# Kernel optimization log

Measured on AMD Instinct MI355X. Metric: run time of the kernel, lower is better.

The kernel has to match this reference:

```python
"""Hybrid streaming-encoder trunk: DEPTH layers of a single sandwich-normalised mixer sub-layer.

Each layer: h = RMSNorm(x); one combined input projection h @ w_in whose columns are split
among three parallel token-mixer branches (each also gets a SiLU gate path of its own width):
  A  multi-scale causal pooling mixer (PoolFormer style, windows 2/4/8/16, cumulative-sum form)
  B  differential attention (Diff-Transformer) with block-causal chunk mask and a shared
     T5 relative-position bias
  C  chunked spatial-gating MLP (gMLP) with lower-triangular 128x128 position mixing per group
Each branch is projected to D_MODEL, the three are merged by per-channel sigmoid gates computed
from h, then one output projection, RMSNorm (post), residual add.

Inputs:  x (BATCH, SEQ, D_MODEL) float32 plus per-layer parameters stacked over DEPTH and one
         relative-bias table shared by all layers.
Output:  (BATCH, SEQ, D_MODEL)
"""
import math
import jax, jax.numpy as jnp
from jax import lax

D_MODEL = 2048
BATCH = 2
SEQ = 4096
DEPTH = 4

CHUNK = 64
N_BRANCH = 3
BRANCH_W = 3 * D_MODEL // 8
D_IN = 9 * BRANCH_W
POOL_WINDOWS = (2, 4, 8, 16)
POOL_GROUPS = len(POOL_WINDOWS)
POOL_GW = BRANCH_W // POOL_GROUPS
DA_QK_DIM = 64
DA_V_DIM = 2 * DA_QK_DIM
DA_HEADS = BRANCH_W // DA_V_DIM
Q_BLOCK = 128
NUM_BUCKETS = 32
MAX_DISTANCE = 128
SGU_CHUNK = 128
SGU_GW = 128
SGU_GROUPS = BRANCH_W // SGU_GW
EPS = 1e-6
NEG_INF = -1e30


def rmsnorm(x, g):
    xf = x.astype(jnp.float32)
    y = xf * lax.rsqrt(jnp.mean(xf * xf, axis=-1, keepdims=True) + EPS)
    return (y * g.astype(jnp.float32)).astype(x.dtype)


def layernorm(x, g, b):
    xf = x.astype(jnp.float32)
    mu = jnp.mean(xf, axis=-1, keepdims=True)
    var = jnp.mean(jnp.square(xf - mu), axis=-1, keepdims=True)
    y = (xf - mu) * lax.rsqrt(var + EPS)
    return (y * g.astype(jnp.float32) + b.astype(jnp.float32)).astype(x.dtype)


def pool_mixer(xa, w, scale):
    """xa (B,S,BRANCH_W); per group g: trailing mean over POOL_WINDOWS[g] frames minus the frame."""
    B, S, _ = xa.shape
    xg = xa.reshape(B, S, POOL_GROUPS, POOL_GW).astype(jnp.float32)
    c = jnp.cumsum(xg, axis=1)
    c = jnp.concatenate([jnp.zeros_like(c[:, :1]), c], axis=1)
    t = jnp.arange(S)
    outs = []
    for g, wl in enumerate(POOL_WINDOWS):
        cg = c[:, :, g]
        upper = cg[:, 1:]
        lower = jnp.concatenate([jnp.zeros_like(cg[:, :wl - 1]), cg[:, :S + 1 - wl]], axis=1)
        count = jnp.minimum(t + 1, wl).astype(jnp.float32)[None, :, None]
        outs.append((upper - lower) / count - xg[:, :, g])
    pooled = jnp.stack(outs, axis=2).astype(xa.dtype)
    mixed = jnp.einsum('bsgc,gcd->bsgd', pooled, w)
    return mixed.reshape(B, S, BRANCH_W) * scale


def t5_bucket(rel):
    """Bidirectional T5 bucketing of rel = key_pos - query_pos."""
    half = NUM_BUCKETS // 2
    max_exact = half // 2
    n = jnp.abs(rel)
    nf = jnp.maximum(n, max_exact).astype(jnp.float32)
    large = max_exact + (jnp.log(nf / max_exact) / math.log(MAX_DISTANCE / max_exact)
                         * (half - max_exact)).astype(jnp.int32)
    large = jnp.minimum(large, half - 1)
    return jnp.where(rel > 0, half, 0) + jnp.where(n < max_exact, n, large)


def diff_attention(q, k, v, lam, subln_g, rel_bias, lambda_init):
    """q,k,v (B,S,BRANCH_W); returns (B,S,BRANCH_W)."""
    B, S, _ = q.shape
    q = q.reshape(B, S, DA_HEADS, 2, DA_QK_DIM)
    k = k.reshape(B, S, DA_HEADS, 2, DA_QK_DIM)
    v = v.reshape(B, S, DA_HEADS, DA_V_DIM)
    lamf = lam.astype(jnp.float32)
    lam_full = (jnp.exp(jnp.sum(lamf[0] * lamf[1])) - jnp.exp(jnp.sum(lamf[2] * lamf[3]))
                + lambda_init)
    n_blocks = S // Q_BLOCK
    qb = q.reshape(B, n_blocks, Q_BLOCK, DA_HEADS, 2, DA_QK_DIM).transpose(1, 0, 2, 3, 4, 5)
    k1, k2 = k[..., 0, :], k[..., 1, :]
    k_pos = jnp.arange(S)
    k_chunk = k_pos // CHUNK
    table = rel_bias.astype(jnp.float32)
    scale = DA_QK_DIM ** -0.5

    def block(args):
        qblk, bi = args
        q_pos = bi * Q_BLOCK + jnp.arange(Q_BLOCK)
        mask = k_chunk[None, :] <= (q_pos // CHUNK)[:, None]
        bias = table[t5_bucket(k_pos[None, :] - q_pos[:, None])]
        bias = bias.transpose(2, 0, 1)[None]
        s1 = jnp.einsum('bqhd,bkhd->bhqk', qblk[..., 0, :], k1).astype(jnp.float32) * scale + bias
        s2 = jnp.einsum('bqhd,bkhd->bhqk', qblk[..., 1, :], k2).astype(jnp.float32) * scale + bias
        p1 = jax.nn.softmax(jnp.where(mask, s1, NEG_INF), axis=-1)
        p2 = jax.nn.softmax(jnp.where(mask, s2, NEG_INF), axis=-1)
        attn = (p1 - lam_full * p2).astype(v.dtype)
        return jnp.einsum('bhqk,bkhd->bqhd', attn, v)

    o = lax.map(block, (qb, jnp.arange(n_blocks)))
    o = o.transpose(1, 0, 2, 3, 4).reshape(B, S, DA_HEADS, DA_V_DIM)
    o = rmsnorm(o, subln_g) * (1.0 - lambda_init)
    return o.reshape(B, S, BRANCH_W)


def spatial_gating(u, v, norm_g, norm_b, w_s, b_s):
    """u,v (B,S,BRANCH_W); v mixed over positions within 128-frame chunks, per channel group."""
    B, S, _ = u.shape
    v = layernorm(v, norm_g, norm_b)
    nc = S // SGU_CHUNK
    vc = v.reshape(B, nc, SGU_CHUNK, SGU_GROUPS, SGU_GW)
    w_m = w_s * jnp.tril(jnp.ones((SGU_CHUNK, SGU_CHUNK), w_s.dtype))
    mixed = jnp.einsum('gpq,bnqgc->bnpgc', w_m, vc) + b_s.T[None, None, :, :, None]
    return u * mixed.reshape(B, S, BRANCH_W)


def hybrid_layer(x, rel_bias, g_pre, w_in, w_gate, pool_w, pool_scale, lam, subln_g,
                 sgu_norm_g, sgu_norm_b, sgu_w, sgu_b, w_branch, w_out, g_post, lambda_init):
    B, S, D = x.shape
    h = rmsnorm(x, g_pre)
    proj = h @ w_in
    a_x, a_g, q, k, v, b_g, c_u, c_v, c_g = jnp.split(proj, 9, axis=-1)
    y_a = pool_mixer(a_x, pool_w, pool_scale) * jax.nn.silu(a_g)
    y_b = diff_attention(q, k, v, lam, subln_g, rel_bias, lambda_init) * jax.nn.silu(b_g)
    y_c = spatial_gating(jax.nn.gelu(c_u), jax.nn.gelu(c_v), sgu_norm_g, sgu_norm_b,
                         sgu_w, sgu_b) * jax.nn.silu(c_g)
    branches = jnp.stack([y_a, y_b, y_c], axis=2)
    up = jnp.einsum('bsnw,nwd->bsnd', branches, w_branch)
    gates = jax.nn.sigmoid(h @ w_gate).reshape(B, S, N_BRANCH, D)
    merged = jnp.sum(gates * up, axis=2)
    out = merged @ w_out
    return x + rmsnorm(out, g_post)


def setup_inputs(seed: int = 0) -> dict:
    key = jax.random.key(seed)
    ks = jax.random.split(key, 16)
    f32 = jnp.float32
    nrm = lambda k, shape, s: jax.random.normal(k, shape, f32) * s
    return {
        "x": nrm(ks[0], (BATCH, SEQ, D_MODEL), 1.0),
        "rel_bias": nrm(ks[1], (NUM_BUCKETS, DA_HEADS), 0.5),
        "g_pre": 1.0 + nrm(ks[2], (DEPTH, D_MODEL), 0.05),
        "w_in": nrm(ks[3], (DEPTH, D_MODEL, D_IN), D_MODEL ** -0.5),
        "w_gate": nrm(ks[4], (DEPTH, D_MODEL, N_BRANCH * D_MODEL), D_MODEL ** -0.5),
        "pool_w": nrm(ks[5], (DEPTH, POOL_GROUPS, POOL_GW, POOL_GW), POOL_GW ** -0.5),
        "pool_scale": 1.0 + nrm(ks[6], (DEPTH, BRANCH_W), 0.05),
        "lam": nrm(ks[7], (DEPTH, 4, DA_QK_DIM), 0.1),
        "subln_g": 1.0 + nrm(ks[8], (DEPTH, DA_V_DIM), 0.05),
        "sgu_norm_g": 1.0 + nrm(ks[9], (DEPTH, BRANCH_W), 0.05),
        "sgu_norm_b": nrm(ks[10], (DEPTH, BRANCH_W), 0.02),
        "sgu_w": nrm(ks[11], (DEPTH, SGU_GROUPS, SGU_CHUNK, SGU_CHUNK), SGU_CHUNK ** -0.5),
        "sgu_b": 1.0 + nrm(ks[12], (DEPTH, SGU_GROUPS, SGU_CHUNK), 0.02),
        "w_branch": nrm(ks[13], (DEPTH, N_BRANCH, BRANCH_W, D_MODEL), BRANCH_W ** -0.5),
        "w_out": nrm(ks[14], (DEPTH, D_MODEL, D_MODEL), D_MODEL ** -0.5),
        "g_post": 1.0 + nrm(ks[15], (DEPTH, D_MODEL), 0.05),
    }


def reference(x, rel_bias, g_pre, w_in, w_gate, pool_w, pool_scale, lam, subln_g,
              sgu_norm_g, sgu_norm_b, sgu_w, sgu_b, w_branch, w_out, g_post):
    for i in range(DEPTH):
        lambda_init = 0.8 - 0.6 * math.exp(-0.3 * i)
        x = hybrid_layer(x, rel_bias, g_pre[i], w_in[i], w_gate[i], pool_w[i], pool_scale[i],
                         lam[i], subln_g[i], sgu_norm_g[i], sgu_norm_b[i], sgu_w[i], sgu_b[i],
                         w_branch[i], w_out[i], g_post[i], lambda_init)
    return x
```

## Files before the change

### kernel.hip

```cpp
#include <hip/hip_runtime.h>
#include <hip/hip_cooperative_groups.h>
#include <cstdio>
#include <cstdint>
namespace cg = cooperative_groups;
namespace pg8 {
#define PG8_LAS __attribute__((address_space(3)))
typedef unsigned short bf16_t;
typedef short bf16x8 __attribute__((ext_vector_type(8)));
typedef float f32x4 __attribute__((ext_vector_type(4)));
typedef unsigned u32x4 __attribute__((ext_vector_type(4)));
constexpr int BM = 256, BK = 64, HALF = 128, HTB = HALF * BK * 2  , STAGE_BYTES = 8 * HTB, NXCD = 8, WGM = 8;

__host__ __device__ __forceinline__ int lds_byte(int r, int c) { const int st = (r >> 4) * 2 + (c >> 5), rr = r & 15, cc = c & 31, ob = rr * 64 + cc * 2; return st * 1024 + (ob ^ (((ob >> 9) & 1) << 5)); }
__host__ __device__ __forceinline__ void stage_rc(int b, int& R, int& C) { const int st = b / 1024, sb = b % 1024, swz = sb ^ (((sb >> 9) & 1) << 5); R = (st >> 1) * 16 + swz / 64; C = (st & 1) * 32 + (swz % 64) / 2; }
__host__ __device__ __forceinline__ int perm32(int rho) { const int n = rho >> 4, i = rho & 15; return 8 * (i >> 2) + 4 * n + (i & 3); }

struct Unit { int pm, pn; };
struct Gemm { const bf16_t* A; const bf16_t* Bt; int M, N, K; };

struct StaticOrder {
    int nM, nN, nwg, G, c;
    __host__ __device__ void init(int M, int N, int G_, int c_) { nM = M / BM; nN = N / BM; nwg = nM * nN; G = G_; c = c_; }
    __host__ __device__ bool next(int i, Unit& u) const {
        const long L = (long)i * G + c; if (L >= nwg) return false;
// ... 11 lines not shown
    const f32x2 av = __builtin_elementwise_abs(v), d = av * 0.2316418882f + 1.0f;
    f32x2 t; t.x = __builtin_amdgcn_rcpf(d.x); t.y = __builtin_amdgcn_rcpf(d.y);
    f32x2 q = t * 0.5307027145f + (-0.7265760135f); q = q * t + 0.7107068705f; q = q * t + (-0.142248368f); q = q * t + 0.127414796f; q = q * t;
    const f32x2 s = (v * v) * (-0.72134752044f);
    f32x2 e; e.x = __builtin_amdgcn_exp2f(s.x); e.y = __builtin_amdgcn_exp2f(s.y);
    const f32x2 m = v * (q * e), r = v - m;
    f32x2 o; o.x = v.x < 0.f ? m.x : r.x; o.y = v.y < 0.f ? m.y : r.y; return o;
}


__device__ __forceinline__ float bf_lo(unsigned u) { return __uint_as_float(u << 16); }
__device__ __forceinline__ float bf_hi(unsigned u) { return __uint_as_float(u & 0xffff0000u); }
__device__ __forceinline__ float act_sig(float x, float na, float nb, bool mulx) {
    const float z = x * (na + nb * x * x);
    const float s = __builtin_amdgcn_rcpf(1.0f + __builtin_amdgcn_exp2f(z));
    return mulx ? x * s : s;
}
constexpr int TOK = 8192, BRW = 768, NGATE = 6144, DMODEL = 2048;
struct EpiG1 {
    static constexpr bool PERM = true, AFTER_DRAIN = false;
    bf16_t* proj; bf16_t* gates;
    __device__ __forceinline__ void operator()(const f32x4 (&acc)[2][2][4][2], const Unit& u, int wr, int wc, int fr, int fq) const {
        const int row0 = u.pm * BM + wr * 64 + fr; const int pn = u.pn;
        bf16_t* base; int ldc, colt, act;
        if (pn < 27) { const int s = pn / 3; base = proj + (size_t)s * TOK * BRW; ldc = BRW; colt = (pn - 3 * s) * BM; act = (s == 1 || s == 5 || s == 8) ? 1 : ((s == 6 || s == 7) ? 2 : 0); }
        else { base = gates; ldc = NGATE; colt = (pn - 27) * BM; act = 3; }
        const int col0 = colt + wc * 32 + 8 * fq;
        if (act == 0) {
#pragma unroll
            for (int ai = 0; ai < 2; ++ai)
#pragma unroll
                for (int m = 0; m < 4; ++m) { bf16_t* rowp = base + (size_t)(row0 + ai * HALF + m * 16) * ldc + col0;
#pragma unroll
                    for (int bj = 0; bj < 2; ++bj) { const f32x4 v0 = acc[ai][bj][m][0], v1 = acc[ai][bj][m][1];
                        u32x4 w; w.x = cvt_pk_bf16(v0[0], v0[1]); w.y = cvt_pk_bf16(v0[2], v0[3]); w.z = cvt_pk_bf16(v1[0], v1[1]); w.w = cvt_pk_bf16(v1[2], v1[3]);
// ... 2 lines not shown
            const float L2E = 1.4426950408889634f;
            const float na = (act == 2) ? -L2E * 1.5957691216057308f : -L2E, nb = (act == 2) ? -L2E * 1.5957691216057308f * 0.044715f : 0.f; const bool mulx = (act != 3);
#pragma unroll
            for (int ai = 0; ai < 2; ++ai)
#pragma unroll
                for (int m = 0; m < 4; ++m) { bf16_t* rowp = base + (size_t)(row0 + ai * HALF + m * 16) * ldc + col0;
#pragma unroll
                    for (int bj = 0; bj < 2; ++bj) { const f32x4 v0 = acc[ai][bj][m][0], v1 = acc[ai][bj][m][1];
                        u32x4 w; w.x = cvt_pk_bf16(act_sig(v0[0], na, nb, mulx), act_sig(v0[1], na, nb, mulx)); w.y = cvt_pk_bf16(act_sig(v0[2], na, nb, mulx), act_sig(v0[3], na, nb, mulx));
                        w.z = cvt_pk_bf16(act_sig(v1[0], na, nb, mulx), act_sig(v1[1], na, nb, mulx)); w.w = cvt_pk_bf16(act_sig(v1[2], na, nb, mulx), act_sig(v1[3], na, nb, mulx));
                        *(u32x4*)(rowp + bj * HALF) = w; } }
        }
    }
};
struct EpiG2 {
    static constexpr bool PERM = true, AFTER_DRAIN = false;
    const bf16_t* gates; float* part; bf16_t* merged;
    __device__ __forceinline__ void operator()(const f32x4 (&acc)[2][2][4][2], const Unit& u, int wr, int wc, int fr, int fq) const {
        const int n = u.pm >> 5, pm = u.pm & 31, pn = u.pn & 7;
        const int row0 = pm * BM + wr * 64 + fr, col0 = pn * BM + wc * 32 + 8 * fq;
#pragma unroll
        for (int ai = 0; ai < 2; ++ai)
#pragma unroll
            for (int m = 0; m < 4; ++m) { const size_t r = (size_t)(row0 + ai * HALF + m * 16);
#pragma unroll
                for (int bj = 0; bj < 2; ++bj) { const int c = col0 + bj * HALF;
                    const u32x4 g = *(const u32x4*)(gates + r * NGATE + n * DMODEL + c);
                    f32x4 v0 = acc[ai][bj][m][0], v1 = acc[ai][bj][m][1];
                    v0[0] *= bf_lo(g.x); v0[1] *= bf_hi(g.x); v0[2] *= bf_lo(g.y); v0[3] *= bf_hi(g.y); v1[0] *= bf_lo(g.z); v1[1] *= bf_hi(g.z); v1[2] *= bf_lo(g.w); v1[3] *= bf_hi(g.w);
                    float* pp = part + r * DMODEL + c;
                    if (n == 0) { *(f32x4*)pp = v0; *(f32x4*)(pp + 4) = v1; }
                    else { v0 += *(const f32x4*)pp; v1 += *(const f32x4*)(pp + 4);
                        if (n == 1) { *(f32x4*)pp = v0; *(f32x4*)(pp + 4) = v1; }
                        else { u32x4 w; w.x = cvt_pk_bf16(v0[0], v0[1]); w.y = cvt_pk_bf16(v0[2], v0[3]); w.z = cvt_pk_bf16(v1[0], v1[1]); w.w = cvt_pk_bf16(v1[2], v1[3]); *(u32x4*)(merged + r * DMODEL + c) = w; } }
                } }
    }
};
struct G2Order {
    int G, c;
    __device__ bool next(int i, Unit& u) const { const int k = i / 3, n = i - 3 * k; const int pr = c + k * G; if (pr >= 256) return false; u.pm = n * 32 + (pr >> 3); u.pn = n * 8 + (pr & 7); return true; }
    __device__ __forceinline__ void a_ready(const Unit&) const {}
    __device__ __forceinline__ void done(const Unit&) const {}
};
struct EpiG3 {
    static constexpr bool PERM = true, AFTER_DRAIN = false;
    float* out;
    __device__ __forceinline__ void operator()(const f32x4 (&acc)[2][2][4][2], const Unit& u, int wr, int wc, int fr, int fq) const {
        const int row0 = u.pm * BM + wr * 64 + fr, col0 = u.pn * BM + wc * 32 + 8 * fq;
#pragma unroll
        for (int ai = 0; ai < 2; ++ai)
#pragma unroll
            for (int m = 0; m < 4; ++m) { float* rowp = out + (size_t)(row0 + ai * HALF + m * 16) * DMODEL + col0;
#pragma unroll
                for (int bj = 0; bj < 2; ++bj) { *(f32x4*)(rowp + bj * HALF) = acc[ai][bj][m][0]; *(f32x4*)(rowp + bj * HALF + 4) = acc[ai][bj][m][1]; } }
    }
};
template <class Epi, class Sched, bool ALIGN_EPI = false, bool SP2 = false>
__device__ __forceinline__ void gemm_phase(PG8_LAS unsigned char* lds, const Gemm g, const Sched& S, const Epi& E) {
    int tid_ = threadIdx.x; asm volatile("" : "+v"(tid_));
    const int tid = tid_, wid = __builtin_amdgcn_readfirstlane(tid >> 6), lane = tid & 63, wr = wid >> 2, wc = wid & 3, fr = lane & 15, fq = lane >> 4;
    const int K = g.K, nt = K / BK;
    unsigned voffA[2], voffB[2];
#pragma unroll
    for (int i = 0; i < 2; ++i) { int R, C; stage_rc(tid * 16 + i * 8192, R, C); const int Rb = Epi::PERM ? ((R & ~31) + perm32(R & 31)) : R;
        voffA[i] = (unsigned)(R * K + C) * 2u; voffB[i] = (unsigned)(Rb * K + C) * 2u; }
    const size_t kstep = (size_t)(BK * 2);
    const size_t hstep = (size_t)HALF * K * 2;
    const size_t tstep = 2 * hstep;
    const unsigned ldsw = (unsigned)wid * 1024u;
// ... 29 lines not shown
        if (wr == 1) PG8_BAR;
        PG8_WAIT_V(2); PG8_BAR;
        PG8_STAGE(PG8_SB(1, 0), cB + kstep, voffB); PG8_STAGE(PG8_SA(1, 0), cA + kstep, voffA); PG8_STAGE(PG8_SB(1, 1), cB + hstep + kstep, voffB);
        PG8_WAIT_V(6); PG8_BAR;
    } else {
        PG8_STAGE(PG8_SB(0, 0), cB, voffB); PG8_STAGE(PG8_SA(0, 0), cA, voffA); PG8_STAGE(PG8_SB(0, 1), cB + hstep, voffB); PG8_STAGE(PG8_SA(0, 1), cA + hstep, voffA);
        if (wr == 1) PG8_BAR;
        PG8_WAIT_V(4); PG8_BAR;
        PG8_STAGE(PG8_SB(1, 0), cB + kstep, voffB); PG8_STAGE(PG8_SA(1, 0), cA + kstep, voffA); PG8_STAGE(PG8_SB(1, 1), cB + hstep + kstep, voffB);
        PG8_WAIT_V(6); PG8_BAR;
    }
    for (;;) {
        const bool has_next = S.next(ui + 1, nxt);
        const char* nA = has_next ? (const char*)g.A + (size_t)nxt.pm * tstep : cA; const char* nB = has_next ? (const char*)g.Bt + (size_t)nxt.pn * tstep : cB;
        for (int t = 0; t < nt; t += 2) {
            const bool last = (t == nt - 2);
            const char* a1 = cA + (size_t)(t + 1) * kstep;
            const char* a2 = last ? nA : cA + (size_t)(t + 2) * kstep; const char* b2 = last ? nB : cB + (size_t)(t + 2) * kstep;
            const char* a3 = a2 + kstep; const char* b3 = b2 + kstep;
            if (last && has_next) S.a_ready(nxt);
            if constexpr (SP2) {
            PG8_LDB(B0, 0, 0); PG8_LDB(B1, 0, 1); PG8_SCHED; PG8_LDA(At, 0, 0); PG8_STAGE(PG8_SA(1, 1), a1 + hstep, voffA);
            PG8_WAIT_V(8); PG8_WAIT_L(0); PG8_BAR; PG8_MMA(0, 0, At, B0); PG8_MMA(0, 1, At, B1); PG8_BAR; PG8_SCHED;
            PG8_LDA(At, 0, 1); PG8_STAGE(PG8_SB(0, 0), b2, voffB); PG8_STAGE(PG8_SB(0, 1), b2 + hstep, voffB); PG8_STAGE(PG8_SA(0, 0), a2, voffA);
            PG8_WAIT_V(8); PG8_WAIT_L(0); PG8_BAR; PG8_MMA(1, 0, At, B0); PG8_MMA(1, 1, At, B1); PG8_BAR; PG8_SCHED;
            PG8_LDB(B0, 1, 0); PG8_LDB(B1, 1, 1); PG8_SCHED; PG8_LDA(At, 1, 0); PG8_STAGE(PG8_SA(0, 1), a2 + hstep, voffA);
            PG8_WAIT_V(8); PG8_WAIT_L(0); PG8_BAR; PG8_MMA(0, 0, At, B0); PG8_MMA(0, 1, At, B1); PG8_BAR; PG8_SCHED;
            PG8_LDA(At, 1, 1); PG8_STAGE(PG8_SB(1, 0), b3, voffB); PG8_STAGE(PG8_SB(1, 1), b3 + hstep, voffB); PG8_STAGE(PG8_SA(1, 0), a3, voffA);
            PG8_WAIT_V(8); PG8_WAIT_L(0); PG8_BAR; PG8_MMA(1, 0, At, B0); PG8_MMA(1, 1, At, B1); PG8_BAR; PG8_SCHED;
            } else {
// ... 52 lines not shown
#ifndef PG8_ALIGN
#define PG8_ALIGN true
#endif

#define LAS __attribute__((address_space(3)))
typedef unsigned short bf16_t;
typedef short bf16x8 __attribute__((ext_vector_type(8)));
typedef short s16x4 __attribute__((ext_vector_type(4)));
typedef float f32x4 __attribute__((ext_vector_type(4)));
typedef float f32x2 __attribute__((ext_vector_type(2)));
typedef unsigned u32x4 __attribute__((ext_vector_type(4)));
typedef unsigned u32x2 __attribute__((ext_vector_type(2)));
using pg8::cvt_pk_bf16; using pg8::bf_lo; using pg8::bf_hi;

constexpr int NB = 2, SEQ = 4096, DM = 2048, DEPTH = 4, M = NB * SEQ, BW = 768, DIN = 6912, NGT = 6144, N1 = DIN + NGT;
constexpr int NH = 6;
constexpr float EPS = 1e-6f, L2E = 1.4426950408889634f;
constexpr int NWAVES = 8, NTHR = 512;
constexpr int LDS_BYTES = 147456;

constexpr size_t SZ_W1T = (size_t)N1 * DM * 2, SZ_WBT = (size_t)3 * DM * BW * 2, SZ_WOT = (size_t)DM * DM * 2, SZ_WPT = (size_t)4 * 192 * 192 * 2;
constexpr size_t WS_W1T = 1u << 20;
constexpr size_t WS_WBT = WS_W1T + DEPTH * SZ_W1T;
constexpr size_t WS_WOT = WS_WBT + DEPTH * SZ_WBT;
constexpr size_t WS_WPT = WS_WOT + DEPTH * SZ_WOT;
constexpr size_t WS_H = (WS_WPT + DEPTH * SZ_WPT + 4095) & ~(size_t)4095;
constexpr size_t WS_PROJ = WS_H + (size_t)M * DM * 2;
constexpr size_t WS_GATES = WS_PROJ + (size_t)9 * M * BW * 2;
constexpr size_t WS_Y = WS_GATES + (size_t)M * NGT * 2;
constexpr size_t WS_MERGED = WS_Y + (size_t)3 * M * BW * 2;
constexpr size_t WS_OUT = WS_MERGED + (size_t)M * DM * 2;
// ... 34 lines not shown
#pragma unroll
    for (int j = 0; j < 8; ++j) { const f32x4 gg = gr[64 * j]; u32x2 w; w.x = cvt_pk_bf16(v[j].x * rstd * gg.x, v[j].y * rstd * gg.y); w.y = cvt_pk_bf16(v[j].z * rstd * gg.z, v[j].w * rstd * gg.w); o8[64 * j] = w; }
}

constexpr int I_IN = 32 * 216, I_G = 32 * 192, I_B1 = 12 * 64, I_B = 3 * I_B1, I_O = 32 * 64, I_P1 = 18, I_P = 4 * I_P1, I_LAYER = I_IN + I_G + I_B + I_O + I_P;

__device__ __forceinline__ void prologue(const Params& p, LAS unsigned char* lds, int vcu, int G) {
    int tid = threadIdx.x; asm volatile("" : "+v"(tid)); const int lane = tid & 63, wave = __builtin_amdgcn_readfirstlane(tid >> 6); const int gw = vcu * NWAVES + wave, NGW = G * NWAVES;
    LAS float* scr = (LAS float*)(lds + wave * 16384);
    unsigned char* ws = p.ws;
    for (int it = gw; it < DEPTH * I_LAYER; it += NGW) {
        const int l = it / I_LAYER; int r = it - l * I_LAYER;
        bf16_t* w1t = (bf16_t*)(ws + WS_W1T + l * SZ_W1T);
        if (r < I_IN) { transpose_item(p.w_in + (size_t)l * DM * DIN, DM, DIN, w1t, 0, scr, r, lane); continue; } r -= I_IN;
        if (r < I_G) { transpose_item(p.w_gate + (size_t)l * DM * NGT, DM, NGT, w1t, DIN, scr, r, lane); continue; } r -= I_G;
        if (r < I_B) { const int n = r / I_B1, rr = r - n * I_B1; transpose_item(p.w_branch + (size_t)(l * 3 + n) * BW * DM, BW, DM, (bf16_t*)(ws + WS_WBT + l * SZ_WBT) + (size_t)n * DM * BW, 0, scr, rr, lane); continue; } r -= I_B;
        if (r < I_O) { transpose_item(p.w_out + (size_t)l * DM * DM, DM, DM, (bf16_t*)(ws + WS_WOT + l * SZ_WOT), 0, scr, r, lane); continue; } r -= I_O;
        { const int g = r / I_P1, rr = r - g * I_P1; transpose_item(p.pool_w + (size_t)(l * 4 + g) * 192 * 192, 192, 192, (bf16_t*)(ws + WS_WPT + l * SZ_WPT) + g * 192 * 192, 0, scr, rr, lane); }
    }
    for (int m = gw; m < M; m += NGW) rms_row_to_bf16(p.x + (size_t)m * DM, p.g_pre, (bf16_t*)(ws + WS_H) + (size_t)m * DM, lane);
}

__device__ __forceinline__ void rowpass(const float* xin, float* xout, const float* outb, const float* gpost, const float* gnext, bf16_t* H, int vcu, int G) {
    int tid = threadIdx.x; asm volatile("" : "+v"(tid)); const int lane = tid & 63, wave = __builtin_amdgcn_readfirstlane(tid >> 6); const int gw = vcu * NWAVES + wave, NGW = G * NWAVES;
    for (int m = gw; m < M; m += NGW) {
        const f32x4* o4 = (const f32x4*)(outb + (size_t)m * DM) + lane; const f32x4* x4 = (const f32x4*)(xin + (size_t)m * DM) + lane;
        f32x4* xo = (f32x4*)(xout + (size_t)m * DM) + lane; const f32x4* gp = (const f32x4*)gpost + lane;
        f32x4 o[8]; float ss = 0.f;
#pragma unroll
        for (int j = 0; j < 8; ++j) { o[j] = o4[64 * j]; ss += dot4(o[j]); }
        const float rstd = 1.0f / sqrtf(wave_sum(ss) * (1.f / DM) + EPS);
// ... 33 lines not shown
    const int fr = lane & 15, fq = lane >> 4;
    f32x4 acc[12];
#pragma unroll
    for (int d = 0; d < 12; ++d) acc[d] = (f32x4){0.f, 0.f, 0.f, 0.f};
    const LAS unsigned char* prow = lds + (16 * wave + fr) * 400 + fq * 16;
    const bf16_t* wbase = wpt + g * 192 * 192 + fr * 192 + fq * 8;
#pragma unroll
    for (int ks = 0; ks < 6; ++ks) { const bf16x8 pf = *(const LAS bf16x8*)(prow + ks * 64);
#pragma unroll
        for (int d = 0; d < 12; ++d) { const bf16x8 wf = *(const bf16x8*)(wbase + d * 16 * 192 + ks * 32); acc[d] = MFMA16(wf, pf, acc[d]); } }
    const int t = t0 + 16 * wave + fr;
#pragma unroll
    for (int d = 0; d < 12; ++d) { const int col = g * 192 + 16 * d + 4 * fq;
        const f32x4 sc = *(const f32x4*)(pscale + col); const u32x2 gg = *(const u32x2*)(ag + (size_t)t * BW + col);
        const f32x4 v = acc[d] * sc * (f32x4){bf_lo(gg.x), bf_hi(gg.x), bf_lo(gg.y), bf_hi(gg.y)};
        u32x2 w; w.x = cvt_pk_bf16(v.x, v.y); w.y = cvt_pk_bf16(v.z, v.w); *(u32x2*)(y0 + (size_t)t * BW + col) = w; }
    __syncthreads();
}

__device__ __forceinline__ void sgu_unit(LAS unsigned char* lds, int u, const bf16_t* cu, const bf16_t* cv, const bf16_t* cgt, const float* ng, const float* nb, const float* wsf, const float* bs, bf16_t* y2) {
    int tid = threadIdx.x; asm volatile("" : "+v"(tid)); const int lane = tid & 63, wave = __builtin_amdgcn_readfirstlane(tid >> 6);
    const int ci = u / 6, g = u - 6 * ci, t0 = ci * 128;
    LAS f32x2* stats = (LAS f32x2*)(lds + 34816);
    { const int q = tid >> 2, part = tid & 3; const u32x4* src = (const u32x4*)(cv + (size_t)(t0 + q) * BW + part * 192);
        float s = 0.f, s2 = 0.f;
#pragma unroll 6
        for (int i = 0; i < 24; ++i) { const u32x4 v = src[i];
            const float a0 = bf_lo(v.x), a1 = bf_hi(v.x), a2 = bf_lo(v.y), a3 = bf_hi(v.y), a4 = bf_lo(v.z), a5 = bf_hi(v.z), a6 = bf_lo(v.w), a7 = bf_hi(v.w);
            s += ((a0 + a1) + (a2 + a3)) + ((a4 + a5) + (a6 + a7)); s2 += ((a0 * a0 + a1 * a1) + (a2 * a2 + a3 * a3)) + ((a4 * a4 + a5 * a5) + (a6 * a6 + a7 * a7)); }
        s += __shfl_xor(s, 1); s += __shfl_xor(s, 2); s2 += __shfl_xor(s2, 1); s2 += __shfl_xor(s2, 2);
        const float mean = s * (1.f / BW); float var = s2 * (1.f / BW) - mean * mean; var = var > 0.f ? var : 0.f;
// ... 22 lines not shown
            const int q0 = 32 * ks + 8 * fq; const float* wp = wsf + (size_t)(g * 128 + pp) * 128 + q0;
            f32x4 a = *(const f32x4*)wp, b = *(const f32x4*)(wp + 4);
            a.x = (q0 + 0 <= pp) ? a.x : 0.f; a.y = (q0 + 1 <= pp) ? a.y : 0.f; a.z = (q0 + 2 <= pp) ? a.z : 0.f; a.w = (q0 + 3 <= pp) ? a.w : 0.f;
            b.x = (q0 + 4 <= pp) ? b.x : 0.f; b.y = (q0 + 5 <= pp) ? b.y : 0.f; b.z = (q0 + 6 <= pp) ? b.z : 0.f; b.w = (q0 + 7 <= pp) ? b.w : 0.f;
            u32x4 wv; wv.x = cvt_pk_bf16(a.x, a.y); wv.y = cvt_pk_bf16(a.z, a.w); wv.z = cvt_pk_bf16(b.x, b.y); wv.w = cvt_pk_bf16(b.z, b.w);
            const bf16x8 wf = mk8(wv);
#pragma unroll
            for (int c = 0; c < 8; ++c) { const bf16x8 vf = *(const LAS bf16x8*)(lds + (16 * c + fr) * 272 + q0 * 2); acc[c] = MFMA16(vf, wf, acc[c]); }
        }
    }
    const int t = t0 + pp; const float bias = bs[g * 128 + pp];
#pragma unroll
    for (int c = 0; c < 8; ++c) { const int col = g * 128 + 16 * c + 4 * fq;
        const u32x2 uu = *(const u32x2*)(cu + (size_t)t * BW + col), gg = *(const u32x2*)(cgt + (size_t)t * BW + col);
        const f32x4 v = (acc[c] + bias) * (f32x4){bf_lo(uu.x), bf_hi(uu.x), bf_lo(uu.y), bf_hi(uu.y)} * (f32x4){bf_lo(gg.x), bf_hi(gg.x), bf_lo(gg.y), bf_hi(gg.y)};
        u32x2 w; w.x = cvt_pk_bf16(v.x, v.y); w.y = cvt_pk_bf16(v.z, v.w); *(u32x2*)(y2 + (size_t)t * BW + col) = w; }
    __syncthreads();
}

constexpr int AK_STRIDE = 272, AV_STRIDE = 288, AK_BYTES = 64 * AK_STRIDE, AV_BYTES = 64 * AV_STRIDE, AV_OFF = 2 * AK_BYTES, ATBL_OFF = AV_OFF + 2 * AV_BYTES;
typedef short v4i16_t __attribute__((ext_vector_type(4)));
__device__ __forceinline__ s16x4 vtr(const LAS unsigned char* p) { return __builtin_bit_cast(s16x4, __builtin_amdgcn_ds_read_tr16_b64_v4i16((LAS v4i16_t*)p)); }

__device__ __forceinline__ void attn_unit(LAS unsigned char* lds, int bh, int qb, const bf16_t* Qs, const bf16_t* Ks, const bf16_t* Vs, const bf16_t* bg, const float* rel_bias, const float* lam, const float* subg, float lambda_init, bf16_t* y1) {
    int tid = threadIdx.x; asm volatile("" : "+v"(tid)); const int lane = tid & 63, wave = __builtin_amdgcn_readfirstlane(tid >> 6);
    const int b = bh / NH, h = bh - NH * b;
    const int fr = lane & 15, fq = lane >> 4;
    const int nt = 2 * qb + 2, jmax = 2 * qb + (wave >> 2), jnear = 2 * qb - 2;
    LAS float* tbl = (LAS float*)(lds + ATBL_OFF);
    { const int rel = tid - 256, n = rel < 0 ? -rel : rel;
      const int large = 8 + (n >= 12) + (n >= 16) + (n >= 23) + (n >= 32) + (n >= 46) + (n >= 64) + (n >= 91);
// ... 93 lines not shown
            *(LAS u32x4*)(lds + AV_OFF + bo * AV_BYTES + srow * AV_STRIDE + sch * 16) = sv0; *(LAS u32x4*)(lds + AV_OFF + bo * AV_BYTES + (srow + 32) * AV_STRIDE + sch * 16) = sv1; }
        __syncthreads();
    }
    l1 += __shfl_xor(l1, 16); l1 += __shfl_xor(l1, 32); l2 += __shfl_xor(l2, 16); l2 += __shfl_xor(l2, 32);
    const float i1 = 1.0f / l1, i2 = lam_full / l2;
    float ss = 0.f;
#pragma unroll
    for (int d = 0; d < 8; ++d) { o1[d] = o1[d] * i1 - o2[d] * i2; ss += dot4(o1[d]); }
    ss += __shfl_xor(ss, 16); ss += __shfl_xor(ss, 32);
    const float rs = (1.0f / sqrtf(ss * (1.f / 128.f) + EPS)) * (1.0f - lambda_init);
    const size_t t = rowbase + qpos;
#pragma unroll
    for (int d = 0; d < 8; ++d) { const int dv = 16 * d + 4 * fq; const int col = h * 128 + dv;
        const f32x4 sg = *(const f32x4*)(subg + dv); const u32x2 gg = *(const u32x2*)(bg + t * BW + col);
        const f32x4 v = o1[d] * rs * sg * (f32x4){bf_lo(gg.x), bf_hi(gg.x), bf_lo(gg.y), bf_hi(gg.y)};
        u32x2 w; w.x = cvt_pk_bf16(v.x, v.y); w.y = cvt_pk_bf16(v.z, v.w); *(u32x2*)(y1 + t * BW + col) = w; }
}

__global__ void __launch_bounds__(NTHR) mega_fwd(Params p) {
    extern __shared__ __attribute__((aligned(16))) unsigned char lds_raw[];
    cg::grid_group grid = cg::this_grid();
    LAS unsigned char* lds = (LAS unsigned char*)lds_raw;
    const int G = gridDim.x, bx = blockIdx.x;
    const int vcu = (G % 8 == 0) ? (bx % 8) * (G / 8) + bx / 8 : bx;
    unsigned char* ws = p.ws;
    bf16_t* H = (bf16_t*)(ws + WS_H); bf16_t* PROJ = (bf16_t*)(ws + WS_PROJ); bf16_t* GATES = (bf16_t*)(ws + WS_GATES); bf16_t* Y = (bf16_t*)(ws + WS_Y);
    bf16_t* MERGED = (bf16_t*)(ws + WS_MERGED); float* OUTB = (float*)(ws + WS_OUT);
    const size_t SEC = (size_t)M * BW;

    prologue(p, lds, vcu, G);
    grid.sync();

    for (int l = 0; l < DEPTH; ++l) {
        const float lambda_init = 0.8f - 0.6f * __expf(-0.3f * (float)l);
#ifndef NO_G1
        { pg8::Gemm g{H, (const bf16_t*)(ws + WS_W1T + l * SZ_W1T), M, N1, DM}; pg8::StaticOrder S; S.init(M, N1, G, bx);
          pg8::EpiG1 E{PROJ, GATES};
          pg8::gemm_phase<pg8::EpiG1, pg8::StaticOrder, true, true>(lds, g, S, E); }
#endif
        grid.sync();
        {
#ifndef NO_ATTN
          for (int r = 0;; ++r) { const int u = r * G + ((r & 1) ? (G - 1 - vcu) : vcu); if (u >= 384) break;
              attn_unit(lds, u % 12, 31 - u / 12, PROJ + 2 * SEC, PROJ + 3 * SEC, PROJ + 4 * SEC, PROJ + 5 * SEC, p.rel_bias, p.lam + l * 256, p.subln_g + l * 128, lambda_init, Y + SEC); }
#endif
#ifndef NO_POOL
          for (int u = vcu; u < 256; u += G)
              pool_unit(lds, u, PROJ, PROJ + SEC, (const bf16_t*)(ws + WS_WPT + l * SZ_WPT), p.pool_scale + l * BW, Y);
#endif
#ifndef NO_SGU
          for (int r = 0;; ++r) { const int u = r * G + ((r & 1) ? (G - 1 - vcu) : vcu); if (u >= 384) break;
              sgu_unit(lds, u, PROJ + 6 * SEC, PROJ + 7 * SEC, PROJ + 8 * SEC, p.sgu_ng + l * BW, p.sgu_nb + l * BW, p.sgu_w + (size_t)l * 6 * 128 * 128, p.sgu_b + l * 6 * 128, Y + 2 * SEC); }
#endif
        }
        grid.sync();
#ifndef NO_G2
        { pg8::Gemm g{Y, (const bf16_t*)(ws + WS_WBT + l * SZ_WBT), 3 * M, 3 * DM, BW}; pg8::G2Order S{G, vcu};
          pg8::EpiG2 E{GATES, OUTB, MERGED};
          pg8::gemm_phase<pg8::EpiG2, pg8::G2Order, true, true>(lds, g, S, E); }
#endif
        grid.sync();
#ifndef NO_G3
        { pg8::Gemm g{MERGED, (const bf16_t*)(ws + WS_WOT + l * SZ_WOT), M, DM, DM}; pg8::StaticOrder S; S.init(M, DM, G, bx);
          pg8::EpiG3 E{OUTB};
          pg8::gemm_phase<pg8::EpiG3, pg8::StaticOrder, true, true>(lds, g, S, E); }
#endif
        grid.sync();
        rowpass(l == 0 ? p.x : p.out, p.out, OUTB, p.g_post + l * DM, (l + 1 < DEPTH) ? p.g_pre + (l + 1) * DM : nullptr, H, vcu, G);
        if (l + 1 < DEPTH) grid.sync();
    }
}

extern "C" void kernel_launch(void* const* d_in, const int* in_sizes, int n_in, void* d_out, int out_size, void* d_ws, size_t ws_size, hipStream_t stream) {
    static int grid = 0;
    if (grid == 0) {
        if (n_in != 16 || in_sizes[0] != M * DM || out_size != M * DM || ws_size < WS_END) { fprintf(stderr, "kernel_launch: unexpected shapes / workspace (%zu < %zu); nothing launched\n", ws_size, (size_t)WS_END); grid = -1; return; }
        int dev = 0, cus = 0, per_cu = 0;
        hipGetDevice(&dev); hipDeviceGetAttribute(&cus, hipDeviceAttributeMultiprocessorCount, dev);
        if (hipFuncSetAttribute((const void*)mega_fwd, hipFuncAttributeMaxDynamicSharedMemorySize, LDS_BYTES) != hipSuccess) { fprintf(stderr, "kernel_launch: hipFuncSetAttribute failed\n"); grid = -1; return; }
        if (hipOccupancyMaxActiveBlocksPerMultiprocessor(&per_cu, (const void*)mega_fwd, NTHR, LDS_BYTES) != hipSuccess || per_cu < 1) { fprintf(stderr, "kernel_launch: occupancy query failed (%d)\n", per_cu); (void)hipGetLastError(); per_cu = 1; }
        grid = cus * per_cu;
    }
    if (grid < 0) return;
    Params p{};
// ... 9 lines not shown
```

Baseline: 4.028 ms.

## Fuse branch projections into one K-concatenated GEMM with mid-loop gate rescaling; add XCD barrier

Interleaves the three branch outputs into one Y buffer of width 3*BW, so the branch projection becomes a single M x D GEMM with K=2304 and no partial-sum round trips through an fp32 buffer. Per-branch sigmoid gates are applied by rescaling the accumulator mid-K with gate ratios (g_prev/g_next) and multiplying by the last gate in the epilogue, with sigmoid clamped away from zero. Grid-wide cooperative syncs are replaced by a hierarchical per-XCD atomic barrier with spin timeouts. The change also adds debug repetition and deferral macros, and the ratio trick carries a precision risk.

```diff
diff --git a/kernel.hip b/kernel.hip
--- a/kernel.hip
+++ b/kernel.hip
@@ -3,6 +3,9 @@
 #include <cstdio>
 #include <cstdint>
 namespace cg = cooperative_groups;
+#ifndef REP_MASK
+#define REP_MASK 0
+#endif
 namespace pg8 {
 #define PG8_LAS __attribute__((address_space(3)))
 typedef unsigned short bf16_t;
@@ -49,11 +52,11 @@
 __device__ __forceinline__ float act_sig(float x, float na, float nb, bool mulx) {
     const float z = x * (na + nb * x * x);
     const float s = __builtin_amdgcn_rcpf(1.0f + __builtin_amdgcn_exp2f(z));
-    return mulx ? x * s : s;
+    return mulx ? x * s : fmaxf(s, 1e-18f);
 }
 constexpr int TOK = 8192, BRW = 768, NGATE = 6144, DMODEL = 2048;
 struct EpiG1 {
-    static constexpr bool PERM = true, AFTER_DRAIN = false;
+    static constexpr bool PERM = true, AFTER_DRAIN = false, MID = false;
     bf16_t* proj; bf16_t* gates;
     __device__ __forceinline__ void operator()(const f32x4 (&acc)[2][2][4][2], const Unit& u, int wr, int wc, int fr, int fq) const {
         const int row0 = u.pm * BM + wr * 64 + fr; const int pn = u.pn;
@@ -86,7 +89,7 @@
     }
 };
 struct EpiG2 {
-    static constexpr bool PERM = true, AFTER_DRAIN = false;
+    static constexpr bool PERM = true, AFTER_DRAIN = false, MID = false;
     const bf16_t* gates; float* part; bf16_t* merged;
     __device__ __forceinline__ void operator()(const f32x4 (&acc)[2][2][4][2], const Unit& u, int wr, int wc, int fr, int fq) const {
         const int n = u.pm >> 5, pm = u.pm & 31, pn = u.pn & 7;
@@ -115,7 +118,7 @@
     __device__ __forceinline__ void done(const Unit&) const {}
 };
 struct EpiG3 {
-    static constexpr bool PERM = true, AFTER_DRAIN = false;
+    static constexpr bool PERM = true, AFTER_DRAIN = false, MID = false;
     float* out;
     __device__ __forceinline__ void operator()(const f32x4 (&acc)[2][2][4][2], const Unit& u, int wr, int wc, int fr, int fq) const {
         const int row0 = u.pm * BM + wr * 64 + fr, col0 = u.pn * BM + wc * 32 + 8 * fq;
@@ -125,6 +128,39 @@
             for (int m = 0; m < 4; ++m) { float* rowp = out + (size_t)(row0 + ai * HALF + m * 16) * DMODEL + col0;
 #pragma unroll
                 for (int bj = 0; bj < 2; ++bj) { *(f32x4*)(rowp + bj * HALF) = acc[ai][bj][m][0]; *(f32x4*)(rowp + bj * HALF + 4) = acc[ai][bj][m][1]; } }
+    }
+};
+
+struct EpiG2h {
+    static constexpr bool PERM = true, AFTER_DRAIN = false, MID = true;
+    const bf16_t* gates; bf16_t* merged;
+    __device__ __forceinline__ void mid(f32x4 (&acc)[2][2][4][2], const Unit& u, int s, int wr, int wc, int fr, int fq) const {
+        int row0 = u.pm * BM + wr * 64 + fr; const int col0 = u.pn * BM + wc * 32 + 8 * fq;
+        asm volatile("" : "+v"(row0));
+#pragma unroll
+        for (int ai = 0; ai < 2; ++ai)
+#pragma unroll
+            for (int m = 0; m < 4; ++m) { const bf16_t* gp = gates + (size_t)(row0 + ai * HALF + m * 16) * NGATE + (s - 1) * DMODEL + col0;
+#pragma unroll
+                for (int bj = 0; bj < 2; ++bj) { const u32x4 a = *(const u32x4*)(gp + bj * HALF), b = *(const u32x4*)(gp + DMODEL + bj * HALF);
+                    f32x4 r0, r1;
+                    r0[0] = bf_lo(a.x) * __builtin_amdgcn_rcpf(bf_lo(b.x)); r0[1] = bf_hi(a.x) * __builtin_amdgcn_rcpf(bf_hi(b.x)); r0[2] = bf_lo(a.y) * __builtin_amdgcn_rcpf(bf_lo(b.y)); r0[3] = bf_hi(a.y) * __builtin_amdgcn_rcpf(bf_hi(b.y));
+                    r1[0] = bf_lo(a.z) * __builtin_amdgcn_rcpf(bf_lo(b.z)); r1[1] = bf_hi(a.z) * __builtin_amdgcn_rcpf(bf_hi(b.z)); r1[2] = bf_lo(a.w) * __builtin_amdgcn_rcpf(bf_lo(b.w)); r1[3] = bf_hi(a.w) * __builtin_amdgcn_rcpf(bf_hi(b.w));
+                    acc[ai][bj][m][0] *= r0; acc[ai][bj][m][1] *= r1; asm volatile("" ::: "memory"); } }
+    }
+    __device__ __forceinline__ void operator()(const f32x4 (&acc)[2][2][4][2], const Unit& u, int wr, int wc, int fr, int fq) const {
+        const int row0 = u.pm * BM + wr * 64 + fr, col0 = u.pn * BM + wc * 32 + 8 * fq;
+#pragma unroll
+        for (int ai = 0; ai < 2; ++ai)
+#pragma unroll
+            for (int m = 0; m < 4; ++m) { const size_t r = (size_t)(row0 + ai * HALF + m * 16);
+#pragma unroll
+                for (int bj = 0; bj < 2; ++bj) { const int c = col0 + bj * HALF;
+                    const u32x4 g = *(const u32x4*)(gates + r * NGATE + 2 * DMODEL + c);
+                    const f32x4 v0 = acc[ai][bj][m][0], v1 = acc[ai][bj][m][1];
+                    u32x4 w; w.x = cvt_pk_bf16(v0[0] * bf_lo(g.x), v0[1] * bf_hi(g.x)); w.y = cvt_pk_bf16(v0[2] * bf_lo(g.y), v0[3] * bf_hi(g.y));
+                    w.z = cvt_pk_bf16(v1[0] * bf_lo(g.z), v1[1] * bf_hi(g.z)); w.w = cvt_pk_bf16(v1[2] * bf_lo(g.w), v1[3] * bf_hi(g.w));
+                    *(u32x4*)(merged + r * DMODEL + c) = w; } }
     }
 };
 template <class Epi, class Sched, bool ALIGN_EPI = false, bool SP2 = false>
@@ -184,6 +220,7 @@
         const bool has_next = S.next(ui + 1, nxt);
         const char* nA = has_next ? (const char*)g.A + (size_t)nxt.pm * tstep : cA; const char* nB = has_next ? (const char*)g.Bt + (size_t)nxt.pn * tstep : cB;
         for (int t = 0; t < nt; t += 2) {
+            if constexpr (Epi::MID) { if (t == 12 || t == 24) E.mid(acc, cur, t / 12, wr, wc, fr, fq); }
             const bool last = (t == nt - 2);
             const char* a1 = cA + (size_t)(t + 1) * kstep;
             const char* a2 = last ? nA : cA + (size_t)(t + 2) * kstep; const char* b2 = last ? nB : cB + (size_t)(t + 2) * kstep;
@@ -266,7 +303,7 @@
 using pg8::cvt_pk_bf16; using pg8::bf_lo; using pg8::bf_hi;
 
 constexpr int NB = 2, SEQ = 4096, DM = 2048, DEPTH = 4, M = NB * SEQ, BW = 768, DIN = 6912, NGT = 6144, N1 = DIN + NGT;
-constexpr int NH = 6;
+constexpr int NH = 6, YW = 3 * BW;
 constexpr float EPS = 1e-6f, L2E = 1.4426950408889634f;
 constexpr int NWAVES = 8, NTHR = 512;
 constexpr int LDS_BYTES = 147456;
@@ -331,7 +368,7 @@
         bf16_t* w1t = (bf16_t*)(ws + WS_W1T + l * SZ_W1T);
         if (r < I_IN) { transpose_item(p.w_in + (size_t)l * DM * DIN, DM, DIN, w1t, 0, scr, r, lane); continue; } r -= I_IN;
         if (r < I_G) { transpose_item(p.w_gate + (size_t)l * DM * NGT, DM, NGT, w1t, DIN, scr, r, lane); continue; } r -= I_G;
-        if (r < I_B) { const int n = r / I_B1, rr = r - n * I_B1; transpose_item(p.w_branch + (size_t)(l * 3 + n) * BW * DM, BW, DM, (bf16_t*)(ws + WS_WBT + l * SZ_WBT) + (size_t)n * DM * BW, 0, scr, rr, lane); continue; } r -= I_B;
+        if (r < I_B) { transpose_item(p.w_branch + (size_t)l * YW * DM, YW, DM, (bf16_t*)(ws + WS_WBT + l * SZ_WBT), 0, scr, r, lane); continue; } r -= I_B;
         if (r < I_O) { transpose_item(p.w_out + (size_t)l * DM * DM, DM, DM, (bf16_t*)(ws + WS_WOT + l * SZ_WOT), 0, scr, r, lane); continue; } r -= I_O;
         { const int g = r / I_P1, rr = r - g * I_P1; transpose_item(p.pool_w + (size_t)(l * 4 + g) * 192 * 192, 192, 192, (bf16_t*)(ws + WS_WPT + l * SZ_WPT) + g * 192 * 192, 0, scr, rr, lane); }
     }
@@ -395,7 +432,7 @@
     for (int d = 0; d < 12; ++d) { const int col = g * 192 + 16 * d + 4 * fq;
         const f32x4 sc = *(const f32x4*)(pscale + col); const u32x2 gg = *(const u32x2*)(ag + (size_t)t * BW + col);
         const f32x4 v = acc[d] * sc * (f32x4){bf_lo(gg.x), bf_hi(gg.x), bf_lo(gg.y), bf_hi(gg.y)};
-        u32x2 w; w.x = cvt_pk_bf16(v.x, v.y); w.y = cvt_pk_bf16(v.z, v.w); *(u32x2*)(y0 + (size_t)t * BW + col) = w; }
+        u32x2 w; w.x = cvt_pk_bf16(v.x, v.y); w.y = cvt_pk_bf16(v.z, v.w); *(u32x2*)(y0 + (size_t)t * YW + col) = w; }
     __syncthreads();
 }
 
@@ -448,7 +485,7 @@
     for (int c = 0; c < 8; ++c) { const int col = g * 128 + 16 * c + 4 * fq;
         const u32x2 uu = *(const u32x2*)(cu + (size_t)t * BW + col), gg = *(const u32x2*)(cgt + (size_t)t * BW + col);
         const f32x4 v = (acc[c] + bias) * (f32x4){bf_lo(uu.x), bf_hi(uu.x), bf_lo(uu.y), bf_hi(uu.y)} * (f32x4){bf_lo(gg.x), bf_hi(gg.x), bf_lo(gg.y), bf_hi(gg.y)};
-        u32x2 w; w.x = cvt_pk_bf16(v.x, v.y); w.y = cvt_pk_bf16(v.z, v.w); *(u32x2*)(y2 + (size_t)t * BW + col) = w; }
+        u32x2 w; w.x = cvt_pk_bf16(v.x, v.y); w.y = cvt_pk_bf16(v.z, v.w); *(u32x2*)(y2 + (size_t)t * YW + col) = w; }
     __syncthreads();
 }
 
@@ -572,8 +609,90 @@
     for (int d = 0; d < 8; ++d) { const int dv = 16 * d + 4 * fq; const int col = h * 128 + dv;
         const f32x4 sg = *(const f32x4*)(subg + dv); const u32x2 gg = *(const u32x2*)(bg + t * BW + col);
         const f32x4 v = o1[d] * rs * sg * (f32x4){bf_lo(gg.x), bf_hi(gg.x), bf_lo(gg.y), bf_hi(gg.y)};
-        u32x2 w; w.x = cvt_pk_bf16(v.x, v.y); w.y = cvt_pk_bf16(v.z, v.w); *(u32x2*)(y1 + t * BW + col) = w; }
-}
+        u32x2 w; w.x = cvt_pk_bf16(v.x, v.y); w.y = cvt_pk_bf16(v.z, v.w); *(u32x2*)(y1 + t * YW + col) = w; }
+}
+
+#define XB_TMO      128
+#define XB_XCNT(j)  (256  + 64 * (j))
+#define XB_XSUB(j)  (1280 + 64 * (j))
+#define XB_XGEN(j)  (2304 + 64 * (j))
+#define XB_TOP      3328
+#define XB_TOPGEN   3392
+#define XCD_BAR_WORDS 3456
+#define XB_SPIN_CAP (1u << 18)
+
+__device__ __forceinline__ unsigned xb_ld(unsigned* p)              { return __hip_atomic_load(p, __ATOMIC_RELAXED, __HIP_MEMORY_SCOPE_AGENT); }
+__device__ __forceinline__ unsigned xb_add(unsigned* p, unsigned v) { return __hip_atomic_fetch_add(p, v, __ATOMIC_RELAXED, __HIP_MEMORY_SCOPE_AGENT); }
+__device__ __forceinline__ unsigned xb_xcc_id() { return (unsigned)__builtin_amdgcn_s_getreg((3 << 11) | 20) & 0xFu; }
+#define XB_SPIN(cond, bar) do { unsigned _sp = 0; while (cond) { __builtin_amdgcn_s_sleep(1); \
+    if ((++_sp & 255u) == 0u) { if (xb_ld(&(bar)[XB_TMO])) break; if (_sp > XB_SPIN_CAP) { atomicAdd(&(bar)[XB_TMO], 1u); break; } } } } while (0)
+
+struct XcdBarrier {
+    unsigned* bar; unsigned x;
+    volatile LAS unsigned* st;
+};
+
+__device__ __forceinline__ XcdBarrier xcd_barrier_post(unsigned* bar, volatile LAS unsigned* st) {
+    XcdBarrier b; b.bar = bar; b.x = xb_xcc_id(); b.st = st;
+    if (threadIdx.x == 0) (void)xb_add(&bar[XB_XCNT(b.x)], 1u);
+    return b;
+}
+__device__ __forceinline__ void xcd_barrier_complete(unsigned* bar, unsigned x, unsigned& nloc, unsigned& nx) {
+    const unsigned G = gridDim.x * gridDim.y * gridDim.z;
+    unsigned sum, cnt, mine, sp = 0u;
+    for (;;) {
+        sum = 0u; cnt = 0u; mine = 0u;
+#pragma unroll
+        for (unsigned j = 0; j < 16; ++j) { const unsigned c = xb_ld(&bar[XB_XCNT(j)]); sum += c; cnt += (c > 0u) ? 1u : 0u; mine = (j == x) ? c : mine; }
+        if (sum == G) break;
+        __builtin_amdgcn_s_sleep(1);
+        if ((++sp & 255u) == 0u) { if (xb_ld(&bar[XB_TMO])) break; if (sp > XB_SPIN_CAP) { atomicAdd(&bar[XB_TMO], 1u); break; } }
+    }
+    nloc = mine > 0u ? mine : 1u; nx = cnt > 0u ? cnt : 1u;
+}
+
+__device__ __forceinline__ void xcd_barrier(const XcdBarrier& b) {
+    asm volatile("s_waitcnt vmcnt(0)" ::: "memory");
+    __syncthreads();
+    if (threadIdx.x == 0) {
+        unsigned* bar = b.bar;
+        __builtin_amdgcn_s_waitcnt(0);
+        unsigned nloc = b.st[0], nx = b.st[1];
+        if (nloc == 0u) { xcd_barrier_complete(bar, b.x, nloc, nx); b.st[0] = nloc; b.st[1] = nx; }
+        const unsigned old = xb_add(&bar[XB_XSUB(b.x)], 1u);
+        const unsigned gen = old / nloc;
+        if (old + 1u == (gen + 1u) * nloc) {
+            __builtin_amdgcn_fence(__ATOMIC_RELEASE, "agent");
+            asm volatile("s_waitcnt vmcnt(0)" ::: "memory");
+            const unsigned og = xb_add(&bar[XB_TOP], 1u);
+            const unsigned tg = og / nx;
+            if (og + 1u == (tg + 1u) * nx) xb_add(&bar[XB_TOPGEN], 1u);
+            else XB_SPIN(xb_ld(&bar[XB_TOPGEN]) == tg, bar);
+            __builtin_amdgcn_fence(__ATOMIC_ACQUIRE, "agent");
+            xb_add(&bar[XB_XGEN(b.x)], 1u);
+            asm volatile("s_waitcnt vmcnt(0)" ::: "memory");
+        } else {
+            XB_SPIN(xb_ld(&bar[XB_XGEN(b.x)]) == gen, bar);
+            __builtin_amdgcn_fence(__ATOMIC_ACQUIRE, "agent");
+            asm volatile("s_waitcnt vmcnt(0)" ::: "memory");
+        }
+    }
+    __syncthreads();
+}
+
+#define GSYNC() do { xcd_barrier(xb); if (REP_MASK & 16) xcd_barrier(xb); } while (0)
+constexpr int MISC_OFF = 131072 + 256;
+#ifndef DEFER_REDUNDANT
+#define DEFER_REDUNDANT 1
+#endif
+#ifndef DEFER_FIRST
+#define DEFER_FIRST 0
+#endif
+#ifndef DEFER_COLS
+#define DEFER_COLS 0
+#endif
+struct DeferOrder { int idx; __device__ bool next(int i, pg8::Unit& u) const { if (i > 0 || idx < 0 || idx >= 96) return false; u.pm = idx & 31; u.pn = 48 + (idx >> 5); return true; }
+    __device__ __forceinline__ void a_ready(const pg8::Unit&) const {} __device__ __forceinline__ void done(const pg8::Unit&) const {} };
 
 __global__ void __launch_bounds__(NTHR) mega_fwd(Params p) {
     extern __shared__ __attribute__((aligned(16))) unsigned char lds_raw[];
@@ -586,46 +705,67 @@
     bf16_t* MERGED = (bf16_t*)(ws + WS_MERGED); float* OUTB = (float*)(ws + WS_OUT);
     const size_t SEC = (size_t)M * BW;
 
+    unsigned* barw = (unsigned*)ws;
+    { int t0 = threadIdx.x; if (bx == 0) for (int i = t0; i < XCD_BAR_WORDS; i += NTHR) barw[i] = 0u;
+      if (t0 < 4) ((volatile LAS unsigned*)(lds + MISC_OFF))[t0] = 0u; }
+    __syncthreads();
     prologue(p, lds, vcu, G);
     grid.sync();
+    XcdBarrier xb = xcd_barrier_post(barw, (volatile LAS unsigned*)(lds + MISC_OFF));
 
     for (int l = 0; l < DEPTH; ++l) {
         const float lambda_init = 0.8f - 0.6f * __expf(-0.3f * (float)l);
 #ifndef NO_G1
-        { pg8::Gemm g{H, (const bf16_t*)(ws + WS_W1T + l * SZ_W1T), M, N1, DM}; pg8::StaticOrder S; S.init(M, N1, G, bx);
+        for (int rep = 0; rep < ((REP_MASK & 4) ? 2 : 1); ++rep)
+        { pg8::Gemm g{H, (const bf16_t*)(ws + WS_W1T + l * SZ_W1T), M, N1, DM}; pg8::StaticOrder S; S.init(M, N1 - (DEFER_REDUNDANT ? 0 : DEFER_COLS), G, bx);
           pg8::EpiG1 E{PROJ, GATES};
           pg8::gemm_phase<pg8::EpiG1, pg8::StaticOrder, true, true>(lds, g, S, E); }
 #endif
-        grid.sync();
+        GSYNC();
         {
+#if DEFER_FIRST
+          if (DEFER_COLS) { pg8::Gemm g{H, (const bf16_t*)(ws + WS_W1T + l * SZ_W1T), M, N1, DM}; DeferOrder S{G >= 96 ? vcu - (G - 96) : vcu};
+            pg8::EpiG1 E{PROJ, DEFER_REDUNDANT ? (bf16_t*)OUTB : GATES};
+            pg8::gemm_phase<pg8::EpiG1, DeferOrder, true, true>(lds, g, S, E); }
+#endif
 #ifndef NO_ATTN
+          for (int rep = 0; rep < ((REP_MASK & 1) ? 2 : 1); ++rep)
           for (int r = 0;; ++r) { const int u = r * G + ((r & 1) ? (G - 1 - vcu) : vcu); if (u >= 384) break;
-              attn_unit(lds, u % 12, 31 - u / 12, PROJ + 2 * SEC, PROJ + 3 * SEC, PROJ + 4 * SEC, PROJ + 5 * SEC, p.rel_bias, p.lam + l * 256, p.subln_g + l * 128, lambda_init, Y + SEC); }
+              attn_unit(lds, u % 12, 31 - u / 12, PROJ + 2 * SEC, PROJ + 3 * SEC, PROJ + 4 * SEC, PROJ + 5 * SEC, p.rel_bias, p.lam + l * 256, p.subln_g + l * 128, lambda_init, Y + BW); }
 #endif
 #ifndef NO_POOL
+          for (int rep = 0; rep < ((REP_MASK & 2) ? 2 : 1); ++rep)
           for (int u = vcu; u < 256; u += G)
               pool_unit(lds, u, PROJ, PROJ + SEC, (const bf16_t*)(ws + WS_WPT + l * SZ_WPT), p.pool_scale + l * BW, Y);
 #endif
 #ifndef NO_SGU
+          for (int rep = 0; rep < ((REP_MASK & 2) ? 2 : 1); ++rep)
           for (int r = 0;; ++r) { const int u = r * G + ((r & 1) ? (G - 1 - vcu) : vcu); if (u >= 384) break;
-              sgu_unit(lds, u, PROJ + 6 * SEC, PROJ + 7 * SEC, PROJ + 8 * SEC, p.sgu_ng + l * BW, p.sgu_nb + l * BW, p.sgu_w + (size_t)l * 6 * 128 * 128, p.sgu_b + l * 6 * 128, Y + 2 * SEC); }
+              sgu_unit(lds, u, PROJ + 6 * SEC, PROJ + 7 * SEC, PROJ + 8 * SEC, p.sgu_ng + l * BW, p.sgu_nb + l * BW, p.sgu_w + (size_t)l * 6 * 128 * 128, p.sgu_b + l * 6 * 128, Y + 2 * BW); }
+#endif
+#if !DEFER_FIRST
+          if (DEFER_COLS) { pg8::Gemm g{H, (const bf16_t*)(ws + WS_W1T + l * SZ_W1T), M, N1, DM}; DeferOrder S{G >= 96 ? vcu - (G - 96) : vcu};
+            pg8::EpiG1 E{PROJ, DEFER_REDUNDANT ? (bf16_t*)OUTB : GATES};
+            pg8::gemm_phase<pg8::EpiG1, DeferOrder, true, true>(lds, g, S, E); }
 #endif
         }
-        grid.sync();
+        GSYNC();
 #ifndef NO_G2
-        { pg8::Gemm g{Y, (const bf16_t*)(ws + WS_WBT + l * SZ_WBT), 3 * M, 3 * DM, BW}; pg8::G2Order S{G, vcu};
-          pg8::EpiG2 E{GATES, OUTB, MERGED};
-          pg8::gemm_phase<pg8::EpiG2, pg8::G2Order, true, true>(lds, g, S, E); }
-#endif
-        grid.sync();
+        for (int rep = 0; rep < ((REP_MASK & 8) ? 2 : 1); ++rep)
+        { pg8::Gemm g{Y, (const bf16_t*)(ws + WS_WBT + l * SZ_WBT), M, DM, YW}; pg8::StaticOrder S; S.init(M, DM, G, bx);
+          pg8::EpiG2h E{GATES, MERGED};
+          pg8::gemm_phase<pg8::EpiG2h, pg8::StaticOrder, true, true>(lds, g, S, E); }
+#endif
+        GSYNC();
 #ifndef NO_G3
+        for (int rep = 0; rep < ((REP_MASK & 8) ? 2 : 1); ++rep)
         { pg8::Gemm g{MERGED, (const bf16_t*)(ws + WS_WOT + l * SZ_WOT), M, DM, DM}; pg8::StaticOrder S; S.init(M, DM, G, bx);
           pg8::EpiG3 E{OUTB};
           pg8::gemm_phase<pg8::EpiG3, pg8::StaticOrder, true, true>(lds, g, S, E); }
 #endif
-        grid.sync();
+        GSYNC();
         rowpass(l == 0 ? p.x : p.out, p.out, OUTB, p.g_post + l * DM, (l + 1 < DEPTH) ? p.g_pre + (l + 1) * DM : nullptr, H, vcu, G);
-        if (l + 1 < DEPTH) grid.sync();
+        if (l + 1 < DEPTH) GSYNC();
     }
 }
 
```

Measured after the change: 3.554 ms. 11.8% less time.
